# Performance work log

Measured on AMD Instinct MI355X. Metric: run time of the kernel, lower is better.

## Reference

```python
"""Hybrid streaming-encoder trunk: DEPTH post-norm (DeepNorm) residual layers, each with
(1) a parallel-head-group token mixer (GLA chunked gated linear attention group + short
gated depthwise-conv group) sharing one combined input projection and one output
projection, and (2) a PEER product-key single-neuron expert channel mixer. Both sub-layers
are modulated per sequence by a conditioning vector c through adaLN shift/scale/gate.
All token mixing is chunk-causal with CHUNK = 64.

Inputs:  x (BATCH, SEQ, D_MODEL) float32, c (BATCH, D_MODEL) float32, per-layer weights
         stacked on a leading DEPTH axis.
Output:  (BATCH, SEQ, D_MODEL).
"""
import jax, jax.numpy as jnp
from jax import lax
import numpy as np

D_MODEL = 2048
BATCH = 8
SEQ = 2048
DEPTH = 4

CHUNK = 64
MIX_WIDTH = D_MODEL
GLA_WIDTH = D_MODEL // 2
GLA_HEADS = 4
GLA_KEY_WIDTH = GLA_WIDTH // 2
GLA_DK = GLA_KEY_WIDTH // GLA_HEADS
GLA_DV = GLA_WIDTH // GLA_HEADS
GLA_GATE_RANK = 16
GLA_GATE_TAU = 16.0
CONV_WIDTH = MIX_WIDTH - GLA_WIDTH
CONV_K = 3
IN_PROJ_WIDTH = 2 * GLA_KEY_WIDTH + 2 * GLA_WIDTH + GLA_GATE_RANK + 3 * CONV_WIDTH
PEER_HEADS = 8
N_KEYS = 128
N_EXPERTS = N_KEYS * N_KEYS
PEER_TOPK = 16
PEER_QDIM = 256
PEER_HALF = PEER_QDIM // 2
PEER_TOKEN_BLOCK = 128
DEEPNORM_ALPHA = (2.0 * DEPTH) ** 0.25
DEEPNORM_BETA = (8.0 * DEPTH) ** -0.25
EPS = 1e-5


def layer_norm(x, g, b):
    xf = x.astype(jnp.float32)
    mu = jnp.mean(xf, axis=-1, keepdims=True)
    var = jnp.mean(jnp.square(xf - mu), axis=-1, keepdims=True)
    y = (xf - mu) * lax.rsqrt(var + EPS) * g.astype(jnp.float32) + b.astype(jnp.float32)
    return y.astype(x.dtype)


def rms_norm(x, g):
    xf = x.astype(jnp.float32)
    y = xf * lax.rsqrt(jnp.mean(jnp.square(xf), axis=-1, keepdims=True) + EPS) * g.astype(jnp.float32)
    return y.astype(x.dtype)


def gla_chunk_state(q, k, v, a_lr, w_gate2, b_gate):
    """Gated linear attention with low-rank data-dependent decay.
    State S (H, DK, DV): S <- diag(alpha_t) S + k_t v_t^T. Frames of chunk c read the state
    at the end of chunk c (own chunk + all earlier frames): o_i = q_i^T S_c.
    q, k: (B,S,GLA_KEY_WIDTH); v: (B,S,GLA_WIDTH); a_lr: (B,S,RANK). Returns (B,S,H,DV) f32."""
    bsz, seq, _ = q.shape
    nc = seq // CHUNK
    f32 = jnp.float32
    qf = q.astype(f32).reshape(bsz, nc, CHUNK, GLA_HEADS, GLA_DK) * (GLA_DK ** -0.5)
    kf = k.astype(f32).reshape(bsz, nc, CHUNK, GLA_HEADS, GLA_DK)
    vf = v.astype(f32).reshape(bsz, nc, CHUNK, GLA_HEADS, GLA_DV)
    gate_logit = jnp.einsum('bsr,rk->bsk', a_lr.astype(f32), w_gate2.astype(f32)) + b_gate.astype(f32)
    log_a = (jax.nn.log_sigmoid(gate_logit) / GLA_GATE_TAU).reshape(bsz, nc, CHUNK, GLA_HEADS, GLA_DK)
    cum = jnp.cumsum(log_a, axis=2)
    total = cum[:, :, -1]
    k_dec = kf * jnp.exp(total[:, :, None] - cum)

    def step(state, xs):
        dec, kc, vc, qc = xs
        state = jnp.exp(dec)[..., None] * state + jnp.einsum('blhk,blhv->bhkv', kc, vc)
        return state, jnp.einsum('blhk,bhkv->blhv', qc, state)

    xs = (jnp.moveaxis(total, 1, 0), jnp.moveaxis(k_dec, 1, 0),
          jnp.moveaxis(vf, 1, 0), jnp.moveaxis(qf, 1, 0))
    init = jnp.zeros((bsz, GLA_HEADS, GLA_DK, GLA_DV), f32)
    _, o = lax.scan(step, init, xs)
    return jnp.moveaxis(o, 0, 1).reshape(bsz, seq, GLA_HEADS, GLA_DV)


def token_mixer(h, w_in, w_gate2, b_gate, gla_norm_g, conv_w, conv_norm_g, w_out):
    """Parallel head groups: GLA group (4 heads, 1024 wide) + short gated conv group
    (1024 depthwise channels). One combined input projection, one output projection."""
    bsz, seq, _ = h.shape
    proj = jnp.einsum('bsd,de->bse', h, w_in)
    widths = [GLA_KEY_WIDTH, GLA_KEY_WIDTH, GLA_WIDTH, GLA_WIDTH, GLA_GATE_RANK,
              CONV_WIDTH, CONV_WIDTH, CONV_WIDTH]
    split_at = np.cumsum(widths)[:-1].tolist()
    q, k, v, r, a_lr, cb, cc, ch = jnp.split(proj, split_at, axis=-1)

    o = gla_chunk_state(q, k, v, a_lr, w_gate2, b_gate).astype(h.dtype)
    o = rms_norm(o, gla_norm_g) * jax.nn.silu(r.reshape(bsz, seq, GLA_HEADS, GLA_DV))
    y_gla = o.reshape(bsz, seq, GLA_WIDTH)

    u = cc * ch
    up = jnp.pad(u, ((0, 0), (CONV_K - 1, 0), (0, 0)))
    conv = conv_w[0] * up[:, :-2] + conv_w[1] * up[:, 1:-1] + conv_w[2] * up[:, 2:]
    y_conv = rms_norm(cb * conv, conv_norm_g)

    y = jnp.concatenate([y_gla, y_conv], axis=-1)
    return jnp.einsum('bse,ed->bsd', y, w_out)


def peer_ffn(h, wq, keys, u_tab, v_tab):
    """PEER: 8 retrieval heads, product keys (2 x N_KEYS sub-keys per head), top-16 per
    half -> 256 candidates -> top-16, softmax gates; expert e adds g_e * v_e * gelu(u_e . x)."""
    bsz, seq, dm = h.shape
    t = bsz * seq
    xt = h.reshape(t, dm)
    q = jnp.einsum('td,de->te', xt, wq).reshape(t, PEER_HEADS, 2, PEER_HALF)
    s = jnp.einsum('thpd,hpnd->thpn', q, keys).astype(jnp.float32)
    sv, si = lax.top_k(s, PEER_TOPK)
    cand = sv[:, :, 0, :, None] + sv[:, :, 1, None, :]
    cv, ci = lax.top_k(cand.reshape(t, PEER_HEADS, PEER_TOPK * PEER_TOPK), PEER_TOPK)
    e1 = jnp.take_along_axis(si[:, :, 0], ci // PEER_TOPK, axis=-1)
    e2 = jnp.take_along_axis(si[:, :, 1], ci % PEER_TOPK, axis=-1)
    experts = e1 * N_KEYS + e2
    gates = jax.nn.softmax(cv, axis=-1).astype(h.dtype)

    nb = t // PEER_TOKEN_BLOCK

    def block(args):
        xb, eb, gb = args
        a = jnp.einsum('thkd,td->thk', u_tab[eb], xb)
        return jnp.einsum('thk,thkd->td', gb * jax.nn.gelu(a), v_tab[eb])

    y = lax.map(block, (xt.reshape(nb, PEER_TOKEN_BLOCK, dm),
                        experts.reshape(nb, PEER_TOKEN_BLOCK, PEER_HEADS, PEER_TOPK),
                        gates.reshape(nb, PEER_TOKEN_BLOCK, PEER_HEADS, PEER_TOPK)))
    return y.reshape(bsz, seq, dm)


def setup_inputs(seed: int = 0) -> dict:
    key = jax.random.key(seed)
    ks = jax.random.split(key, 20)
    nrm = lambda k, shape, s: jax.random.normal(k, shape, jnp.float32) * s
    L, D = DEPTH, D_MODEL
    return {
        "x": nrm(ks[0], (BATCH, SEQ, D), 1.0),
        "c": nrm(ks[1], (BATCH, D), 1.0),
        "ada_w": nrm(ks[2], (L, D, 6 * D), 0.2 * D ** -0.5),
        "ada_b": nrm(ks[3], (L, 6 * D), 0.01),
        "w_in": nrm(ks[4], (L, D, IN_PROJ_WIDTH), D ** -0.5),
        "w_gate2": nrm(ks[5], (L, GLA_GATE_RANK, GLA_KEY_WIDTH), GLA_GATE_RANK ** -0.5),
        "b_gate": nrm(ks[6], (L, GLA_KEY_WIDTH), 0.1),
        "gla_norm_g": 1.0 + nrm(ks[7], (L, GLA_DV), 0.02),
        "conv_w": nrm(ks[8], (L, CONV_K, CONV_WIDTH), CONV_K ** -0.5),
        "conv_norm_g": 1.0 + nrm(ks[9], (L, CONV_WIDTH), 0.02),
        "w_out": nrm(ks[10], (L, MIX_WIDTH, D), DEEPNORM_BETA * MIX_WIDTH ** -0.5),
        "ln1_g": 1.0 + nrm(ks[11], (L, D), 0.02),
        "ln1_b": nrm(ks[12], (L, D), 0.02),
        "peer_wq": nrm(ks[13], (L, D, PEER_HEADS * PEER_QDIM), D ** -0.5),
        "peer_keys": nrm(ks[14], (L, PEER_HEADS, 2, N_KEYS, PEER_HALF), PEER_HALF ** -0.5),
        "peer_u": nrm(ks[15], (L, N_EXPERTS, D), D ** -0.5),
        "peer_v": nrm(ks[16], (L, N_EXPERTS, D), DEEPNORM_BETA * PEER_HEADS ** -0.5),
        "ln2_g": 1.0 + nrm(ks[17], (L, D), 0.02),
        "ln2_b": nrm(ks[18], (L, D), 0.02),
    }


def reference(x, c, ada_w, ada_b, w_in, w_gate2, b_gate, gla_norm_g, conv_w, conv_norm_g,
              w_out, ln1_g, ln1_b, peer_wq, peer_keys, peer_u, peer_v, ln2_g, ln2_b):
    c_act = jax.nn.silu(c)
    for l in range(DEPTH):
        mod = jnp.einsum('bd,de->be', c_act, ada_w[l]) + ada_b[l]
        sh1, sc1, g1, sh2, sc2, g2 = jnp.split(mod[:, None, :], 6, axis=-1)
        h = x * (1.0 + sc1) + sh1
        mix = token_mixer(h, w_in[l], w_gate2[l], b_gate[l], gla_norm_g[l], conv_w[l],
                          conv_norm_g[l], w_out[l])
        x = layer_norm(DEEPNORM_ALPHA * x + (1.0 + g1) * mix, ln1_g[l], ln1_b[l])
        h = x * (1.0 + sc2) + sh2
        ffn = peer_ffn(h, peer_wq[l], peer_keys[l], peer_u[l], peer_v[l])
        x = layer_norm(DEEPNORM_ALPHA * x + (1.0 + g2) * ffn, ln2_g[l], ln2_b[l])
    return x
```

## Files before the change

### kernel.hip

```cpp
#include <hip/hip_runtime.h>
#include <cstdio>
#include <cstdint>
namespace pg8 {
#define PG8_LAS __attribute__((address_space(3)))
typedef unsigned short bf16_t;
typedef short bf16x8 __attribute__((ext_vector_type(8)));
typedef float f32x4 __attribute__((ext_vector_type(4)));
typedef unsigned u32x4 __attribute__((ext_vector_type(4)));
constexpr int BM = 256, BK = 64, HALF = 128, HTB = HALF * BK * 2  , STAGE_BYTES = 8 * HTB, NXCD = 8, WGM = 8;

__host__ __device__ __forceinline__ int lds_byte(int r, int c) { const int st = (r >> 4) * 2 + (c >> 5), rr = r & 15, cc = c & 31, ob = rr * 64 + cc * 2; return st * 1024 + (ob ^ (((ob >> 9) & 1) << 5)); }
__host__ __device__ __forceinline__ void stage_rc(int b, int& R, int& C) { const int st = b / 1024, sb = b % 1024, swz = sb ^ (((sb >> 9) & 1) << 5); R = (st >> 1) * 16 + swz / 64; C = (st & 1) * 32 + (swz % 64) / 2; }
__host__ __device__ __forceinline__ int perm32(int rho) { const int n = rho >> 4, i = rho & 15; return 8 * (i >> 2) + 4 * n + (i & 3); }

struct Unit { int pm, pn; };
struct Gemm { const bf16_t* A; const bf16_t* Bt; int M, N, K; };

struct StaticOrder {
    int nM, nN, nwg, G, c;
    __host__ __device__ void init(int M, int N, int G_, int c_) { nM = M / BM; nN = N / BM; nwg = nM * nN; G = G_; c = c_; }
    __host__ __device__ bool next(int i, Unit& u) const {
        const long L = (long)i * G + c; if (L >= nwg) return false;
        int wgid = (int)L; { const int q = nwg / NXCD, r = nwg % NXCD, xcd = wgid % NXCD, off = wgid / NXCD; wgid = (xcd < r ? xcd * (q + 1) : r * (q + 1) + (xcd - r) * q) + off; }
        const int nig = WGM * nN, gid = wgid / nig, fm = gid * WGM, gsz = (nM - fm) < WGM ? (nM - fm) : WGM;
// ... 430 lines not shown
#pragma unroll
    for (int r = 0; r < 4; ++r) alr[(kh * 64 + 16 * mt + 4 * lq + r) * 16 + l15] = acc[r];
    __syncthreads();
    const int col = tid;
    float wg[16];
#pragma unroll
    for (int r = 0; r < 16; ++r) wg[r] = a.in[5][((size_t)l * RANK + r) * GKW + col];
    const float bgc = a.in[6][l * GKW + col];
    float tot = 0.f;
    for (int j = 0; j < 64; ++j) { float lg = bgc;
#pragma unroll
        for (int r4 = 0; r4 < 4; ++r4) { const f32x4 p = *(const LAS f32x4*)(alr + j * 16 + r4 * 4), q = *(const LAS f32x4*)(alr + (64 + j) * 16 + r4 * 4);
            lg += (p.x + q.x) * wg[r4 * 4] + (p.y + q.y) * wg[r4 * 4 + 1] + (p.z + q.z) * wg[r4 * 4 + 2] + (p.w + q.w) * wg[r4 * 4 + 3]; }
        tot += logsigmoid_f(lg) * (1.0f / 16.0f); }
    float run = 0.f;
    for (int j = 0; j < 64; ++j) { float lg = bgc;
#pragma unroll
        for (int r4 = 0; r4 < 4; ++r4) { const f32x4 p = *(const LAS f32x4*)(alr + j * 16 + r4 * 4), q = *(const LAS f32x4*)(alr + (64 + j) * 16 + r4 * 4);
            lg += (p.x + q.x) * wg[r4 * 4] + (p.y + q.y) * wg[r4 * 4 + 1] + (p.z + q.z) * wg[r4 * 4 + 2] + (p.w + q.w) * wg[r4 * 4 + 3]; }
        run += logsigmoid_f(lg) * (1.0f / 16.0f);
        Ebuf[(size_t)(t0 + j) * GKW + col] = __expf(tot - run); }
    dtot[(size_t)ch * GKW + col] = __expf(tot);
    __syncthreads();
}

__device__ __forceinline__ void gla_unit(const Args& a, LAS unsigned char* lds, int tid, int lane, int wave, int un) {
    const bf16* proj = (const bf16*)(a.ws + WS_PROJ); const float* Ebuf = (const float*)(a.ws + WS_E); const float* dtot = (const float*)(a.ws + WS_DTOT); float* ogla = (float*)(a.ws + WS_OGLA);
    const int dvs = un & 7, hh = (un >> 3) & 3, b = un >> 5;
    LAS bf16* kdT = (LAS bf16*)lds;
    LAS bf16* vT = (LAS bf16*)(lds + 18432);
    LAS bf16* ST = (LAS bf16*)(lds + 18432 + 4608);
    const int l15 = lane & 15, lq = lane >> 4, jl = tid >> 3, d16 = (tid & 7) * 16, dv4 = (tid & 7) * 4, jt = (wave & 3) * 16, dvt = (wave >> 2) * 16;
    f32x4 S0 = (f32x4){0.f, 0.f, 0.f, 0.f}, S1 = (f32x4){0.f, 0.f, 0.f, 0.f};
    v4u kn[2]; f32x4 en[4]; v2u vn; bf16x8 qn[4], qc[4]; f32x4 dn, dc;
#define GLA_LOAD(c) do { const int t0c = b * SEQ + (c) * 64; const bf16* pr = proj + (size_t)(t0c + jl) * NP; \
        kn[0] = *(const v4u*)(pr + PK + hh * 128 + d16); kn[1] = *(const v4u*)(pr + PK + hh * 128 + d16 + 8); \
        _Pragma("unroll") for (int i_ = 0; i_ < 4; ++i_) en[i_] = *(const f32x4*)(Ebuf + (size_t)(t0c + jl) * GKW + hh * 128 + d16 + 4 * i_); \
        vn = *(const v2u*)(pr + PV + hh * 256 + dvs * 32 + dv4); \
        _Pragma("unroll") for (int ks_ = 0; ks_ < 4; ++ks_) qn[ks_] = *(const bf16x8*)(proj + (size_t)(t0c + jt + l15) * NP + PQ + hh * 128 + 32 * ks_ + 8 * lq); \
        dn = *(const f32x4*)(dtot + (size_t)(b * NCH + (c)) * GKW + hh * 128 + 16 * wave + 4 * lq); } while (0)
#define GLA_PREP() do { \
        _Pragma("unroll") for (int i_ = 0; i_ < 16; ++i_) { const unsigned w_ = kn[i_ >> 3][(i_ & 7) >> 1]; const float kf_ = (i_ & 1) ? bfhi(w_) : bflo(w_); \
            kdT[(d16 + i_) * 72 + jl] = (bf16)(pk2(kf_ * en[i_ >> 2][i_ & 3], 0.f) & 0xffffu); } \
        _Pragma("unroll") for (int i_ = 0; i_ < 4; ++i_) { const unsigned w_ = vn[i_ >> 1]; vT[(dv4 + i_) * 72 + jl] = (bf16)((i_ & 1) ? (w_ >> 16) : (w_ & 0xffffu)); } \
        _Pragma("unroll") for (int ks_ = 0; ks_ < 4; ++ks_) qc[ks_] = qn[ks_]; \
        dc = dn; } while (0)
    GLA_LOAD(0); GLA_PREP();
    __syncthreads();
    for (int c = 0; c < NCH; ++c) {
        if (c + 1 < NCH) GLA_LOAD(c + 1);
        S0 = S0 * dc; S1 = S1 * dc;
#pragma unroll
        for (int ks = 0; ks < 2; ++ks) {
            const bf16x8 A = *(const LAS bf16x8*)(kdT + (16 * wave + l15) * 72 + 32 * ks + 8 * lq);
            const bf16x8 B0 = *(const LAS bf16x8*)(vT + l15 * 72 + 32 * ks + 8 * lq), B1 = *(const LAS bf16x8*)(vT + (16 + l15) * 72 + 32 * ks + 8 * lq);
            S0 = __builtin_amdgcn_mfma_f32_16x16x32_bf16(A, B0, S0, 0, 0, 0); S1 = __builtin_amdgcn_mfma_f32_16x16x32_bf16(A, B1, S1, 0, 0, 0); }
        { v2u w0, w1; w0.x = pk2(S0.x, S0.y); w0.y = pk2(S0.z, S0.w); w1.x = pk2(S1.x, S1.y); w1.y = pk2(S1.z, S1.w);
          *(LAS v2u*)(ST + l15 * 136 + 16 * wave + 4 * lq) = w0; *(LAS v2u*)(ST + (16 + l15) * 136 + 16 * wave + 4 * lq) = w1; }
        __syncthreads();
        f32x4 O = (f32x4){0.f, 0.f, 0.f, 0.f};
#pragma unroll
        for (int ks = 0; ks < 4; ++ks) { const bf16x8 A = *(const LAS bf16x8*)(ST + (dvt + l15) * 136 + 32 * ks + 8 * lq); O = __builtin_amdgcn_mfma_f32_16x16x32_bf16(A, qc[ks], O, 0, 0, 0); }
        *(f32x4*)(ogla + (size_t)(b * SEQ + c * 64 + jt + l15) * 1024 + hh * 256 + dvs * 32 + dvt + 4 * lq) = O * 0.08838834764831845f;
        if (c + 1 < NCH) GLA_PREP();
        __syncthreads();
    }
#undef GLA_LOAD
#undef GLA_PREP
}

__device__ __forceinline__ void unpack16(const v4u& p0, const v4u& p1, float (&o)[16]) {
#pragma unroll
    for (int j = 0; j < 4; ++j) { o[2 * j] = bflo(p0[j]); o[2 * j + 1] = bfhi(p0[j]); o[8 + 2 * j] = bflo(p1[j]); o[8 + 2 * j + 1] = bfhi(p1[j]); }
}
__device__ __forceinline__ void mixpost_chunk(const Args& a, int l, int lane, int wave, int ch) {
    const bf16* proj = (const bf16*)(a.ws + WS_PROJ); const float* ogla = (const float*)(a.ws + WS_OGLA); bf16* ybuf = (bf16*)(a.ws + WS_Y);
    const int c0 = 16 * lane, tfirst = ch * 64 + wave * 8, sfirst = tfirst % SEQ;
    float gn[16], cw0[16], cw1[16], cw2[16], cn[16], u1[16], u2[16];
#pragma unroll
    for (int i = 0; i < 16; ++i) { gn[i] = a.in[7][l * 256 + ((c0 + i) & 255)]; cw0[i] = a.in[8][(size_t)l * 3072 + c0 + i]; cw1[i] = a.in[8][(size_t)l * 3072 + 1024 + c0 + i];
        cw2[i] = a.in[8][(size_t)l * 3072 + 2048 + c0 + i]; cn[i] = a.in[9][l * 1024 + c0 + i]; u1[i] = 0.f; u2[i] = 0.f; }
    if (sfirst >= 2) {
        float cc[16], chh[16];
        { const bf16* pr = proj + (size_t)(tfirst - 2) * NP; unpack16(*(const v4u*)(pr + PCC + c0), *(const v4u*)(pr + PCC + c0 + 8), cc); unpack16(*(const v4u*)(pr + PCH + c0), *(const v4u*)(pr + PCH + c0 + 8), chh); }
#pragma unroll
        for (int i = 0; i < 16; ++i) u2[i] = cc[i] * chh[i];
        { const bf16* pr = proj + (size_t)(tfirst - 1) * NP; unpack16(*(const v4u*)(pr + PCC + c0), *(const v4u*)(pr + PCC + c0 + 8), cc); unpack16(*(const v4u*)(pr + PCH + c0), *(const v4u*)(pr + PCH + c0 + 8), chh); }
#pragma unroll
        for (int i = 0; i < 16; ++i) u1[i] = cc[i] * chh[i];
    }
    for (int it = 0; it < 8; ++it) { const int t = tfirst + it; const bf16* pr = proj + (size_t)t * NP;
        float o[16], r[16], cb[16], cc[16], chh[16];
#pragma unroll
        for (int j = 0; j < 4; ++j) { const f32x4 v = *(const f32x4*)(ogla + (size_t)t * 1024 + c0 + 4 * j); o[4 * j] = v.x; o[4 * j + 1] = v.y; o[4 * j + 2] = v.z; o[4 * j + 3] = v.w; }
        unpack16(*(const v4u*)(pr + PR + c0), *(const v4u*)(pr + PR + c0 + 8), r);
        unpack16(*(const v4u*)(pr + PCB + c0), *(const v4u*)(pr + PCB + c0 + 8), cb);
        unpack16(*(const v4u*)(pr + PCC + c0), *(const v4u*)(pr + PCC + c0 + 8), cc);
        unpack16(*(const v4u*)(pr + PCH + c0), *(const v4u*)(pr + PCH + c0 + 8), chh);
        float ss = 0.f;
#pragma unroll
        for (int i = 0; i < 16; ++i) ss += o[i] * o[i];
        ss += __shfl_xor(ss, 1); ss += __shfl_xor(ss, 2); ss += __shfl_xor(ss, 4); ss += __shfl_xor(ss, 8);
        const float rg = rsqrtf(ss * (1.0f / 256.f) + EPS);
        float val[16]; float s2 = 0.f;
#pragma unroll
        for (int i = 0; i < 16; ++i) { const float u0 = cc[i] * chh[i]; val[i] = cb[i] * (cw0[i] * u2[i] + cw1[i] * u1[i] + cw2[i] * u0); s2 += val[i] * val[i]; u2[i] = u1[i]; u1[i] = u0; }
        const float rc = rsqrtf(wave_sum(s2) * (1.0f / 1024.f) + EPS);
        v4u y0, y1, y2, y3;
#pragma unroll
        for (int j = 0; j < 4; ++j) {
            y0[j] = pk2(o[2 * j] * rg * gn[2 * j] * silu_f(r[2 * j]), o[2 * j + 1] * rg * gn[2 * j + 1] * silu_f(r[2 * j + 1]));
            y1[j] = pk2(o[8 + 2 * j] * rg * gn[8 + 2 * j] * silu_f(r[8 + 2 * j]), o[9 + 2 * j] * rg * gn[9 + 2 * j] * silu_f(r[9 + 2 * j]));
            y2[j] = pk2(val[2 * j] * rc * cn[2 * j], val[2 * j + 1] * rc * cn[2 * j + 1]);
            y3[j] = pk2(val[8 + 2 * j] * rc * cn[8 + 2 * j], val[9 + 2 * j] * rc * cn[9 + 2 * j]); }
        bf16* yr = ybuf + (size_t)t * D;
        *(v4u*)(yr + c0) = y0; *(v4u*)(yr + c0 + 8) = y1; *(v4u*)(yr + 1024 + c0) = y2; *(v4u*)(yr + 1024 + c0 + 8) = y3;
    }
}

__device__ __forceinline__ void ln1_chunk(const Args& a, int l, int lane, int wave, int ch) {
    const float* zbuf = (const float*)(a.ws + WS_Z); const float* mod = (const float*)(a.ws + WS_MOD);
    const int b = ch / NCH; const float* mb = mod + ((size_t)l * NB + b) * 6 * D;
    for (int it = 0; it < 8; ++it) { const int t = ch * 64 + wave * 8 + it;
        float z[32];
#pragma unroll
        for (int c = 0; c < 8; ++c) { const f32x4 v0 = *(const f32x4*)(zbuf + (size_t)t * D + (c * 64 + lane) * 4); z[c * 4] = v0.x; z[c * 4 + 1] = v0.y; z[c * 4 + 2] = v0.z; z[c * 4 + 3] = v0.w; }
        ln_tail(z, t, lane, a.in[11] + (size_t)l * D, a.in[12] + (size_t)l * D, (float*)(a.ws + WS_X1), mb + 3 * D, mb + 4 * D, (bf16*)(a.ws + WS_H2), a.ws + WS_HQ8, (float*)(a.ws + WS_HSC));
    }
}

template <int N> __device__ __forceinline__ void bitonic_sort_desc(float (&v)[N]) {
#pragma unroll
    for (int k = 2; k <= N; k <<= 1)
#pragma unroll
        for (int j = k >> 1; j > 0; j >>= 1)
#pragma unroll
            for (int i = 0; i < N; ++i) { const int p = i ^ j; if (p > i) { const bool desc = ((i & k) == 0); const float x = v[i], y = v[p]; const float mx = fmaxf(x, y), mn = fminf(x, y); v[i] = desc ? mx : mn; v[p] = desc ? mn : mx; } }
}
__device__ __forceinline__ void merge_top16(float (&x)[16], const float (&y)[16]) {
#pragma unroll
    for (int i = 0; i < 16; ++i) x[i] = fmaxf(x[i], y[15 - i]);
#pragma unroll
    for (int j = 8; j > 0; j >>= 1)
#pragma unroll
        for (int i = 0; i < 16; ++i) { const int p = i ^ j; if (p > i) { const float u = x[i], w = x[p]; x[i] = fmaxf(u, w); x[p] = fminf(u, w); } }
}
__device__ __forceinline__ void ce_desc(float& ka, int& pa, float& kb, int& pb) { const bool sw = kb > ka; const float k0 = sw ? kb : ka, k1 = sw ? ka : kb; const int p0 = sw ? pb : pa, p1 = sw ? pa : pb; ka = k0; pa = p0; kb = k1; pb = p1; }
__device__ __forceinline__ void bitonic_sort_desc_kp(float (&k)[16], int (&p)[16]) {
#pragma unroll
    for (int kk = 2; kk <= 16; kk <<= 1)
#pragma unroll
        for (int j = kk >> 1; j > 0; j >>= 1)
#pragma unroll
            for (int i = 0; i < 16; ++i) { const int q = i ^ j; if (q > i) { if ((i & kk) == 0) ce_desc(k[i], p[i], k[q], p[q]); else ce_desc(k[q], p[q], k[i], p[i]); } }
}
// ... 49 lines not shown
              w0[q4] = (__float_as_uint(sv[0][4 * q4]) & 127u) | ((__float_as_uint(sv[0][4 * q4 + 1]) & 127u) << 8) | ((__float_as_uint(sv[0][4 * q4 + 2]) & 127u) << 16) | ((__float_as_uint(sv[0][4 * q4 + 3]) & 127u) << 24);
              w1[q4] = (__float_as_uint(sv[1][4 * q4]) & 127u) | ((__float_as_uint(sv[1][4 * q4 + 1]) & 127u) << 8) | ((__float_as_uint(sv[1][4 * q4 + 2]) & 127u) << 16) | ((__float_as_uint(sv[1][4 * q4 + 3]) & 127u) << 24); }
          *(LAS v4u*)(idxb) = w0; *(LAS v4u*)(idxb + 16) = w1; }
        float ck[4][16];
#pragma unroll
        for (int s = 0; s < 64; ++s) {
            if (cand_i(s) >= 0) { const unsigned b0 = __float_as_uint(sv[0][cand_i(s) < 0 ? 0 : cand_i(s)]), b1 = __float_as_uint(sv[1][cand_j(s) < 0 ? 0 : cand_j(s)]);
                const float sum = __uint_as_float(b0 & 0xffffff80u) + __uint_as_float(b1 & 0xffffff80u);
                ck[s >> 4][s & 15] = __uint_as_float((__float_as_uint(sum) & 0xffffff00u) | (unsigned)((cand_i(s) < 0 ? 0 : cand_i(s)) * 16 + (cand_j(s) < 0 ? 0 : cand_j(s)))); }
            else ck[s >> 4][s & 15] = -3.0e38f; }
        bitonic_sort_desc<16>(ck[1]); bitonic_sort_desc<16>(ck[2]);
        merge_top16(ck[0], ck[1]); merge_top16(ck[2], ck[3]); merge_top16(ck[0], ck[2]);
        LDS_WAIT(); asm volatile("" ::: "memory");
        float ex[16]; int ce[16]; float den = 0.f;
        const float cmax = __uint_as_float(__float_as_uint(ck[0][0]) & 0xffffff00u);
#pragma unroll
        for (int i = 0; i < 16; ++i) { const unsigned bits = __float_as_uint(ck[0][i]); ex[i] = __expf(__uint_as_float(bits & 0xffffff00u) - cmax); den += ex[i];
            ce[i] = (int)idxb[(bits >> 4) & 15u] * 128 + (int)idxb[16 + (bits & 15u)]; }
        const float inv = 1.0f / den;
        if (l5 == 0) {
            const int base = (32 * tt + l31) * 128 + h * 16;
#pragma unroll
            for (int i4 = 0; i4 < 4; ++i4) { *(LAS v4u*)(eg_e + base + 4 * i4) = (v4u){(unsigned)ce[4 * i4], (unsigned)ce[4 * i4 + 1], (unsigned)ce[4 * i4 + 2], (unsigned)ce[4 * i4 + 3]};
                *(LAS f32x4*)(eg_g + base + 4 * i4) = (f32x4){ex[4 * i4] * inv, ex[4 * i4 + 1] * inv, ex[4 * i4 + 2] * inv, ex[4 * i4 + 3] * inv}; }
        }
        LDS_WAIT(); asm volatile("" ::: "memory");
    }
}

typedef unsigned char uc4 __attribute__((ext_vector_type(4)));
constexpr int NSLICE = 16, SLICE_SHIFT = 10;
__device__ __forceinline__ int sdot4i(unsigned w, unsigned x, int acc) { return __builtin_amdgcn_sdot4((int)w, (int)x, acc, false); }
__device__ __forceinline__ void fma_ub4(unsigned w, float s, float& y0, float& y1, float& y2, float& y3) { const uc4 b = __builtin_bit_cast(uc4, w); y0 += s * (float)b.x; y1 += s * (float)b.y; y2 += s * (float)b.z; y3 += s * (float)b.w; }
__device__ __forceinline__ float peer_v_rows(float (&y)[32], const unsigned char* vt, const LAS int* se, const LAS float* sw, int base, int n, int lane) {
    float wsum = 0.f;
    for (int k0 = 0; k0 < n; k0 += 8) {
        v4u rw[8][2];
#pragma unroll
        for (int k = 0; k < 8; ++k) if (k0 + k < n) { const int e = __builtin_amdgcn_readfirstlane(se[base + k0 + k]); const unsigned char* row = vt + (size_t)e * D;
            rw[k][0] = *(const v4u*)(row + lane * 16); rw[k][1] = *(const v4u*)(row + (64 + lane) * 16); }
#pragma unroll
        for (int k = 0; k < 8; ++k) if (k0 + k < n) { const float wk = sw[base + k0 + k]; wsum += wk;
#pragma unroll
            for (int c = 0; c < 2; ++c)
#pragma unroll
                for (int d = 0; d < 4; ++d) fma_ub4(rw[k][c][d], wk, y[(c * 4 + d) * 4], y[(c * 4 + d) * 4 + 1], y[(c * 4 + d) * 4 + 2], y[(c * 4 + d) * 4 + 3]); }
    }
    return wsum;
}
__device__ __forceinline__ void peer_tail(const Args& a, int l, int t, int lane, float (&y)[32], float wsum, const float* mb, const float* mbn, bool last) {
    const float* x1buf = (const float*)(a.ws + WS_X1);
    const float woff = 128.0f * wsum;
    float z[32];
#pragma unroll
    for (int c = 0; c < 8; ++c) { const int col = (c * 64 + lane) * 4;
        const f32x4 x0 = *(const f32x4*)(x1buf + (size_t)t * D + col), g0 = *(const f32x4*)(mb + 5 * D + col);
        z[c * 4] = ALPHA * x0.x + (1.f + g0.x) * (y[c * 4] - woff); z[c * 4 + 1] = ALPHA * x0.y + (1.f + g0.y) * (y[c * 4 + 1] - woff);
        z[c * 4 + 2] = ALPHA * x0.z + (1.f + g0.z) * (y[c * 4 + 2] - woff); z[c * 4 + 3] = ALPHA * x0.w + (1.f + g0.w) * (y[c * 4 + 3] - woff); }
    ln_tail(z, t, lane, a.in[17] + (size_t)l * D, a.in[18] + (size_t)l * D, last ? a.out : (float*)(a.ws + WS_X), mbn, mbn + D, last ? (bf16*)nullptr : (bf16*)(a.ws + WS_H), nullptr, nullptr);
}
__device__ __forceinline__ void peer_experts(const Args& a, int l, LAS unsigned char* lds, int lane, int wave, int ch) {
    const float* mod = (const float*)(a.ws + WS_MOD);
    const unsigned char* ut = a.ws + WS_UT + (size_t)l * NE * D; const unsigned char* vt = a.ws + WS_VT + (size_t)l * NE * D; const unsigned char* hq8 = a.ws + WS_HQ8;
    const float* su = (const float*)(a.ws + WS_SU) + (size_t)l * NE; const float* sv = (const float*)(a.ws + WS_SV) + (size_t)l * NE; const float* hsc = (const float*)(a.ws + WS_HSC);
    const LAS int* eg_e = (const LAS int*)lds; const LAS float* eg_g = (const LAS float*)(lds + 32768);
    LAS int* se = (LAS int*)(lds + 65536); LAS float* sw = (LAS float*)(lds + 98304); LAS int* soff = (LAS int*)(lds + LDSCTL_OFF + 256);
    const int b = ch / NCH; const bool last = (l == NL - 1);
    const float* mb = mod + ((size_t)l * NB + b) * 6 * D; const float* mbn = mod + ((size_t)(last ? l : l + 1) * NB + b) * 6 * D;
    const int b5 = (lane >> 5) & 1, b4 = (lane >> 4) & 1, b3 = (lane >> 3) & 1;
    for (int it = 0; it < 8; ++it) {
        const int tl = wave * 8 + it;
        const int e0 = eg_e[tl * 128 + lane], e1 = eg_e[tl * 128 + 64 + lane]; const float g0 = eg_g[tl * 128 + lane], g1 = eg_g[tl * 128 + 64 + lane];
        const int s0 = e0 >> SLICE_SHIFT, s1 = e1 >> SLICE_SHIFT;
        int run = 0, pos0 = 0, pos1 = 0;
#pragma unroll
        for (int s = 0; s < NSLICE; ++s) {
            const unsigned long long m0 = __ballot(s0 == s), m1 = __ballot(s1 == s);
            const int c0 = __popcll(m0), c1 = __popcll(m1);
            const int r0 = __builtin_amdgcn_mbcnt_hi((unsigned)(m0 >> 32), __builtin_amdgcn_mbcnt_lo((unsigned)m0, 0u)), r1 = __builtin_amdgcn_mbcnt_hi((unsigned)(m1 >> 32), __builtin_amdgcn_mbcnt_lo((unsigned)m1, 0u));
            if (s0 == s) pos0 = run + r0;
            if (s1 == s) pos1 = run + c0 + r1;
            if (lane == 0) soff[tl * 17 + s] = run;
            run += c0 + c1;
        }
        if (lane == 0) soff[tl * 17 + 16] = run;
        se[tl * 128 + pos0] = e0; sw[tl * 128 + pos0] = g0; se[tl * 128 + pos1] = e1; sw[tl * 128 + pos1] = g1;
    }
    LDS_WAIT(); asm volatile("" ::: "memory");
    for (int s = 0; s < NSLICE; ++s) {
        for (int it = 0; it < 8; ++it) {
            const int tl = wave * 8 + it, t = ch * 64 + tl;
            const int base = __builtin_amdgcn_readfirstlane(soff[tl * 17 + s]), n = __builtin_amdgcn_readfirstlane(soff[tl * 17 + s + 1]) - base;
            if (n <= 0) continue;
            const v4u hq0 = *(const v4u*)(hq8 + (size_t)t * D + lane * 16), hq1 = *(const v4u*)(hq8 + (size_t)t * D + (64 + lane) * 16);
            const float shs = hsc[t];
            for (int k0 = 0; k0 < n; k0 += 8) {
                v4u rw[8][2];
#pragma unroll
                for (int k = 0; k < 8; ++k) { if (k0 + k < n) { const int e = __builtin_amdgcn_readfirstlane(se[tl * 128 + base + k0 + k]); const unsigned char* row = ut + (size_t)e * D;
                        rw[k][0] = *(const v4u*)(row + lane * 16); rw[k][1] = *(const v4u*)(row + (64 + lane) * 16); }
                    else { rw[k][0] = (v4u){0u, 0u, 0u, 0u}; rw[k][1] = (v4u){0u, 0u, 0u, 0u}; } }
                float p[8];
#pragma unroll
                for (int k = 0; k < 8; ++k) { int acc = 0;
#pragma unroll
                    for (int d = 0; d < 4; ++d) { acc = sdot4i(rw[k][0][d], hq0[d], acc); acc = sdot4i(rw[k][1][d], hq1[d], acc); }
                    p[k] = (float)acc; }
                float q4[4], r2[2];
#pragma unroll
                for (int k = 0; k < 4; ++k) { const float send = b5 ? p[k] : p[k + 4], keep = b5 ? p[k + 4] : p[k]; q4[k] = keep + __shfl_xor(send, 32); }
#pragma unroll
                for (int k = 0; k < 2; ++k) { const float send = b4 ? q4[k] : q4[k + 2], keep = b4 ? q4[k + 2] : q4[k]; r2[k] = keep + __shfl_xor(send, 16); }
                float s1; { const float send = b3 ? r2[0] : r2[1], keep = b3 ? r2[1] : r2[0]; s1 = keep + __shfl_xor(send, 8); }
                s1 += __shfl_xor(s1, 4); s1 += __shfl_xor(s1, 2); s1 += __shfl_xor(s1, 1);
                const int slot = k0 + (lane >> 3); const bool valid = slot < n; const int idx = tl * 128 + base + (valid ? slot : 0);
                const int er = se[idx]; const float gt = sw[idx];
                const float wgt = gt * gelu_tanh_f(s1 * su[er] * shs) * sv[er];
                LDS_WAIT(); asm volatile("" ::: "memory");
                if (valid && (lane & 7) == 0) sw[idx] = wgt;
            }
        }
    }
    LDS_WAIT(); asm volatile("" ::: "memory");
    for (int sub = 0; sub < 4; ++sub) {
        const int tlA = wave * 8 + 2 * sub, tlB = tlA + 1;
        float yA[32], yB[32]; float wsA = 0.f, wsB = 0.f;
#pragma unroll
        for (int i = 0; i < 32; ++i) { yA[i] = 0.f; yB[i] = 0.f; }
        for (int s = 0; s < NSLICE; ++s) {
            { const int base = __builtin_amdgcn_readfirstlane(soff[tlA * 17 + s]), n = __builtin_amdgcn_readfirstlane(soff[tlA * 17 + s + 1]) - base;
              wsA += peer_v_rows(yA, vt, se + tlA * 128, sw + tlA * 128, base, n, lane); }
            { const int base = __builtin_amdgcn_readfirstlane(soff[tlB * 17 + s]), n = __builtin_amdgcn_readfirstlane(soff[tlB * 17 + s + 1]) - base;
              wsB += peer_v_rows(yB, vt, se + tlB * 128, sw + tlB * 128, base, n, lane); }
        }
        peer_tail(a, l, ch * 64 + tlA, lane, yA, wsA, mb, mbn, last);
        peer_tail(a, l, ch * 64 + tlB, lane, yB, wsB, mb, mbn, last);
    }
}

#ifndef MK_PER_PHASE
#define MK_PER_PHASE 0
#endif
__global__ void __launch_bounds__(NTHREADS, 2) mk_fwd(Args a) {
    extern __shared__ __attribute__((aligned(16))) unsigned char lds_raw[];
    LAS unsigned char* lds = (LAS unsigned char*)lds_raw;
    const int tid = threadIdx.x, lane = tid & 63, wave = __builtin_amdgcn_readfirstlane(tid >> 6), G = gridDim.x, bx = blockIdx.x;
    if (tid < 64) ((LAS unsigned*)(lds + LDSCTL_OFF))[tid] = 0u;
    __syncthreads();
    unsigned* ctl = (unsigned*)(a.ws + WS_CTL);
    XcdBarrier bar; bar.bar = ctl + CW_BAR; bar.x = 0; bar.st = nullptr;
    const bool use_bar = (a.ph_hi - a.ph_lo) > 1;
    if (use_bar) bar = xcd_barrier_post(ctl + CW_BAR, (volatile LAS unsigned*)(lds + LDSCTL_OFF));
    const int lo = a.ph_lo, hi = a.ph_hi;
#ifndef PH_MASK
#define PH_MASK 0x1ff
#endif
#define IN(k) (lo <= (k) && (k) < hi)
#define EN(b) ((PH_MASK >> (b)) & 1)
#ifndef REP_MASK
#define REP_MASK 0
#endif
#ifndef REP_EXTRA
#define REP_EXTRA 2
#endif
#define REPS(b) (1 + ((REP_MASK >> (b)) & 1) * REP_EXTRA)
#define REP_BEGIN(b) for (int rep_ = 0; rep_ < REPS(b); ++rep_) {
#define REP_END(b) if (rep_ + 1 < REPS(b)) xcd_barrier(bar); }
#define SEAM(k) do { if (IN((k) + 1)) xcd_barrier(bar); } while (0)
#define PHASE_IDS() int tidp = tid; asm volatile("" : "+v"(tidp)); const int lanep = tidp & 63, wavep = __builtin_amdgcn_readfirstlane(tidp >> 6); (void)lanep; (void)wavep
    if (EN(0) && IN(0)) { REP_BEGIN(0) PHASE_IDS(); ph_prologue_a(a, lds, tidp, lanep, wavep, bx, G); REP_END(0) SEAM(0); }
// ... 69 lines not shown
```

Baseline: 8.202 ms.

## Restructure PEER expert gather around column slices, double-buffer GLA chunk loads

The PEER expert stage stops sorting each token's experts by slice. It now has each lane group gather 16-byte column pieces of 16 expert rows at a time, double-buffered in registers, and reduces partial dot products with a butterfly shuffle into LDS accumulators. The V side does the same, writes the weighted output rows to a global scratch buffer, and the tail re-reads them after a fence. The GLA chunk loop is unrolled by two with ping-pong register prefetch buffers, and two small loops get unroll-2 pragmas. This trades higher register pressure and an extra global round trip for more memory-level parallelism and fewer serialized per-slice loops.

```diff
diff --git a/kernel.hip b/kernel.hip
--- a/kernel.hip
+++ b/kernel.hip
@@ -486,39 +486,45 @@
     LAS bf16* ST = (LAS bf16*)(lds + 18432 + 4608);
     const int l15 = lane & 15, lq = lane >> 4, jl = tid >> 3, d16 = (tid & 7) * 16, dv4 = (tid & 7) * 4, jt = (wave & 3) * 16, dvt = (wave >> 2) * 16;
     f32x4 S0 = (f32x4){0.f, 0.f, 0.f, 0.f}, S1 = (f32x4){0.f, 0.f, 0.f, 0.f};
-    v4u kn[2]; f32x4 en[4]; v2u vn; bf16x8 qn[4], qc[4]; f32x4 dn, dc;
-#define GLA_LOAD(c) do { const int t0c = b * SEQ + (c) * 64; const bf16* pr = proj + (size_t)(t0c + jl) * NP; \
+    v4u kn0[2], kn1[2]; f32x4 en0[4], en1[4]; v2u vn0, vn1; bf16x8 qn0[4], qn1[4], qc[4]; f32x4 dn0, dn1, dc;
+#define GLA_LOAD(c, kn, en, vn, qn, dn) do { const int t0c = b * SEQ + (c) * 64; const bf16* pr = proj + (size_t)(t0c + jl) * NP; \
         kn[0] = *(const v4u*)(pr + PK + hh * 128 + d16); kn[1] = *(const v4u*)(pr + PK + hh * 128 + d16 + 8); \
         _Pragma("unroll") for (int i_ = 0; i_ < 4; ++i_) en[i_] = *(const f32x4*)(Ebuf + (size_t)(t0c + jl) * GKW + hh * 128 + d16 + 4 * i_); \
         vn = *(const v2u*)(pr + PV + hh * 256 + dvs * 32 + dv4); \
         _Pragma("unroll") for (int ks_ = 0; ks_ < 4; ++ks_) qn[ks_] = *(const bf16x8*)(proj + (size_t)(t0c + jt + l15) * NP + PQ + hh * 128 + 32 * ks_ + 8 * lq); \
         dn = *(const f32x4*)(dtot + (size_t)(b * NCH + (c)) * GKW + hh * 128 + 16 * wave + 4 * lq); } while (0)
-#define GLA_PREP() do { \
+#define GLA_PREP(kn, en, vn, qn, dn) do { \
         _Pragma("unroll") for (int i_ = 0; i_ < 16; ++i_) { const unsigned w_ = kn[i_ >> 3][(i_ & 7) >> 1]; const float kf_ = (i_ & 1) ? bfhi(w_) : bflo(w_); \
             kdT[(d16 + i_) * 72 + jl] = (bf16)(pk2(kf_ * en[i_ >> 2][i_ & 3], 0.f) & 0xffffu); } \
         _Pragma("unroll") for (int i_ = 0; i_ < 4; ++i_) { const unsigned w_ = vn[i_ >> 1]; vT[(dv4 + i_) * 72 + jl] = (bf16)((i_ & 1) ? (w_ >> 16) : (w_ & 0xffffu)); } \
         _Pragma("unroll") for (int ks_ = 0; ks_ < 4; ++ks_) qc[ks_] = qn[ks_]; \
         dc = dn; } while (0)
-    GLA_LOAD(0); GLA_PREP();
+#define GLA_BODY(c) do { \
+        S0 = S0 * dc; S1 = S1 * dc; \
+        _Pragma("unroll") for (int ks = 0; ks < 2; ++ks) { \
+            const bf16x8 A_ = *(const LAS bf16x8*)(kdT + (16 * wave + l15) * 72 + 32 * ks + 8 * lq); \
+            const bf16x8 B0_ = *(const LAS bf16x8*)(vT + l15 * 72 + 32 * ks + 8 * lq), B1_ = *(const LAS bf16x8*)(vT + (16 + l15) * 72 + 32 * ks + 8 * lq); \
+            S0 = __builtin_amdgcn_mfma_f32_16x16x32_bf16(A_, B0_, S0, 0, 0, 0); S1 = __builtin_amdgcn_mfma_f32_16x16x32_bf16(A_, B1_, S1, 0, 0, 0); } \
+        { v2u w0_, w1_; w0_.x = pk2(S0.x, S0.y); w0_.y = pk2(S0.z, S0.w); w1_.x = pk2(S1.x, S1.y); w1_.y = pk2(S1.z, S1.w); \
+          *(LAS v2u*)(ST + l15 * 136 + 16 * wave + 4 * lq) = w0_; *(LAS v2u*)(ST + (16 + l15) * 136 + 16 * wave + 4 * lq) = w1_; } \
+        __syncthreads(); \
+        f32x4 O_ = (f32x4){0.f, 0.f, 0.f, 0.f}; \
+        _Pragma("unroll") for (int ks = 0; ks < 4; ++ks) { const bf16x8 A_ = *(const LAS bf16x8*)(ST + (dvt + l15) * 136 + 32 * ks + 8 * lq); O_ = __builtin_amdgcn_mfma_f32_16x16x32_bf16(A_, qc[ks], O_, 0, 0, 0); } \
+        *(f32x4*)(ogla + (size_t)(b * SEQ + (c) * 64 + jt + l15) * 1024 + hh * 256 + dvs * 32 + dvt + 4 * lq) = O_ * 0.08838834764831845f; } while (0)
+    GLA_LOAD(0, kn0, en0, vn0, qn0, dn0); GLA_LOAD(1, kn1, en1, vn1, qn1, dn1);
+    GLA_PREP(kn0, en0, vn0, qn0, dn0);
     __syncthreads();
-    for (int c = 0; c < NCH; ++c) {
-        if (c + 1 < NCH) GLA_LOAD(c + 1);
-        S0 = S0 * dc; S1 = S1 * dc;
-#pragma unroll
-        for (int ks = 0; ks < 2; ++ks) {
-            const bf16x8 A = *(const LAS bf16x8*)(kdT + (16 * wave + l15) * 72 + 32 * ks + 8 * lq);
-            const bf16x8 B0 = *(const LAS bf16x8*)(vT + l15 * 72 + 32 * ks + 8 * lq), B1 = *(const LAS bf16x8*)(vT + (16 + l15) * 72 + 32 * ks + 8 * lq);
-            S0 = __builtin_amdgcn_mfma_f32_16x16x32_bf16(A, B0, S0, 0, 0, 0); S1 = __builtin_amdgcn_mfma_f32_16x16x32_bf16(A, B1, S1, 0, 0, 0); }
-        { v2u w0, w1; w0.x = pk2(S0.x, S0.y); w0.y = pk2(S0.z, S0.w); w1.x = pk2(S1.x, S1.y); w1.y = pk2(S1.z, S1.w);
-          *(LAS v2u*)(ST + l15 * 136 + 16 * wave + 4 * lq) = w0; *(LAS v2u*)(ST + (16 + l15) * 136 + 16 * wave + 4 * lq) = w1; }
+    for (int c = 0; c < NCH; c += 2) {
+        if (c + 2 < NCH) GLA_LOAD(c + 2, kn0, en0, vn0, qn0, dn0);
+        GLA_BODY(c);
+        GLA_PREP(kn1, en1, vn1, qn1, dn1);
         __syncthreads();
-        f32x4 O = (f32x4){0.f, 0.f, 0.f, 0.f};
-#pragma unroll
-        for (int ks = 0; ks < 4; ++ks) { const bf16x8 A = *(const LAS bf16x8*)(ST + (dvt + l15) * 136 + 32 * ks + 8 * lq); O = __builtin_amdgcn_mfma_f32_16x16x32_bf16(A, qc[ks], O, 0, 0, 0); }
-        *(f32x4*)(ogla + (size_t)(b * SEQ + c * 64 + jt + l15) * 1024 + hh * 256 + dvs * 32 + dvt + 4 * lq) = O * 0.08838834764831845f;
-        if (c + 1 < NCH) GLA_PREP();
+        if (c + 3 < NCH) GLA_LOAD(c + 3, kn1, en1, vn1, qn1, dn1);
+        GLA_BODY(c + 1);
+        if (c + 2 < NCH) GLA_PREP(kn0, en0, vn0, qn0, dn0);
         __syncthreads();
     }
+#undef GLA_BODY
 #undef GLA_LOAD
 #undef GLA_PREP
 }
@@ -543,6 +549,7 @@
 #pragma unroll
         for (int i = 0; i < 16; ++i) u1[i] = cc[i] * chh[i];
     }
+#pragma unroll 2
     for (int it = 0; it < 8; ++it) { const int t = tfirst + it; const bf16* pr = proj + (size_t)t * NP;
         float o[16], r[16], cb[16], cc[16], chh[16];
 #pragma unroll
@@ -575,6 +582,7 @@
 __device__ __forceinline__ void ln1_chunk(const Args& a, int l, int lane, int wave, int ch) {
     const float* zbuf = (const float*)(a.ws + WS_Z); const float* mod = (const float*)(a.ws + WS_MOD);
     const int b = ch / NCH; const float* mb = mod + ((size_t)l * NB + b) * 6 * D;
+#pragma unroll 2
     for (int it = 0; it < 8; ++it) { const int t = ch * 64 + wave * 8 + it;
         float z[32];
 #pragma unroll
@@ -690,110 +698,98 @@
 constexpr int NSLICE = 16, SLICE_SHIFT = 10;
 __device__ __forceinline__ int sdot4i(unsigned w, unsigned x, int acc) { return __builtin_amdgcn_sdot4((int)w, (int)x, acc, false); }
 __device__ __forceinline__ void fma_ub4(unsigned w, float s, float& y0, float& y1, float& y2, float& y3) { const uc4 b = __builtin_bit_cast(uc4, w); y0 += s * (float)b.x; y1 += s * (float)b.y; y2 += s * (float)b.z; y3 += s * (float)b.w; }
-__device__ __forceinline__ float peer_v_rows(float (&y)[32], const unsigned char* vt, const LAS int* se, const LAS float* sw, int base, int n, int lane) {
-    float wsum = 0.f;
-    for (int k0 = 0; k0 < n; k0 += 8) {
-        v4u rw[8][2];
-#pragma unroll
-        for (int k = 0; k < 8; ++k) if (k0 + k < n) { const int e = __builtin_amdgcn_readfirstlane(se[base + k0 + k]); const unsigned char* row = vt + (size_t)e * D;
-            rw[k][0] = *(const v4u*)(row + lane * 16); rw[k][1] = *(const v4u*)(row + (64 + lane) * 16); }
-#pragma unroll
-        for (int k = 0; k < 8; ++k) if (k0 + k < n) { const float wk = sw[base + k0 + k]; wsum += wk;
-#pragma unroll
-            for (int c = 0; c < 2; ++c)
-#pragma unroll
-                for (int d = 0; d < 4; ++d) fma_ub4(rw[k][c][d], wk, y[(c * 4 + d) * 4], y[(c * 4 + d) * 4 + 1], y[(c * 4 + d) * 4 + 2], y[(c * 4 + d) * 4 + 3]); }
-    }
-    return wsum;
-}
-__device__ __forceinline__ void peer_tail(const Args& a, int l, int t, int lane, float (&y)[32], float wsum, const float* mb, const float* mbn, bool last) {
+__device__ __forceinline__ void peer_tail(const Args& a, int l, int t, int lane, const float* Yrow, const float* mb, const float* mbn, bool last) {
     const float* x1buf = (const float*)(a.ws + WS_X1);
-    const float woff = 128.0f * wsum;
     float z[32];
 #pragma unroll
-    for (int c = 0; c < 8; ++c) { const int col = (c * 64 + lane) * 4;
-        const f32x4 x0 = *(const f32x4*)(x1buf + (size_t)t * D + col), g0 = *(const f32x4*)(mb + 5 * D + col);
-        z[c * 4] = ALPHA * x0.x + (1.f + g0.x) * (y[c * 4] - woff); z[c * 4 + 1] = ALPHA * x0.y + (1.f + g0.y) * (y[c * 4 + 1] - woff);
-        z[c * 4 + 2] = ALPHA * x0.z + (1.f + g0.z) * (y[c * 4 + 2] - woff); z[c * 4 + 3] = ALPHA * x0.w + (1.f + g0.w) * (y[c * 4 + 3] - woff); }
+    for (int c = 0; c < 2; ++c)
+#pragma unroll
+        for (int k = 0; k < 4; ++k) { const int c8 = 4 * c + k, col = (c8 * 64 + lane) * 4;
+            const f32x4 yv = *(const f32x4*)(Yrow + (c * 64 + lane) * 16 + 4 * k), x0 = *(const f32x4*)(x1buf + (size_t)t * D + col), g0 = *(const f32x4*)(mb + 5 * D + col);
+            z[c8 * 4] = ALPHA * x0.x + (1.f + g0.x) * yv.x; z[c8 * 4 + 1] = ALPHA * x0.y + (1.f + g0.y) * yv.y; z[c8 * 4 + 2] = ALPHA * x0.z + (1.f + g0.z) * yv.z; z[c8 * 4 + 3] = ALPHA * x0.w + (1.f + g0.w) * yv.w; }
     ln_tail(z, t, lane, a.in[17] + (size_t)l * D, a.in[18] + (size_t)l * D, last ? a.out : (float*)(a.ws + WS_X), mbn, mbn + D, last ? (bf16*)nullptr : (bf16*)(a.ws + WS_H), nullptr, nullptr);
 }
-__device__ __forceinline__ void peer_experts(const Args& a, int l, LAS unsigned char* lds, int lane, int wave, int ch) {
+template <class TT, int M> __device__ __forceinline__ void treduce16(TT (&v)[16], int lane) {
+    const bool c0 = (lane & M) != 0, c1 = (lane & (2 * M)) != 0, c2 = (lane & (4 * M)) != 0;
+#pragma unroll
+    for (int m = 0; m < 8; ++m) { const TT keep = c0 ? v[2 * m + 1] : v[2 * m], send = c0 ? v[2 * m] : v[2 * m + 1]; v[m] = keep + __shfl_xor(send, M); }
+#pragma unroll
+    for (int m = 0; m < 4; ++m) { const TT keep = c1 ? v[2 * m + 1] : v[2 * m], send = c1 ? v[2 * m] : v[2 * m + 1]; v[m] = keep + __shfl_xor(send, 2 * M); }
+#pragma unroll
+    for (int m = 0; m < 2; ++m) { const TT keep = c2 ? v[2 * m + 1] : v[2 * m], send = c2 ? v[2 * m] : v[2 * m + 1]; v[m] = keep + __shfl_xor(send, 4 * M); }
+}
+__device__ __forceinline__ void peer_experts(const Args& a, int l, LAS unsigned char* lds, int lane0, int wave, int ch) {
     const float* mod = (const float*)(a.ws + WS_MOD);
     const unsigned char* ut = a.ws + WS_UT + (size_t)l * NE * D; const unsigned char* vt = a.ws + WS_VT + (size_t)l * NE * D; const unsigned char* hq8 = a.ws + WS_HQ8;
     const float* su = (const float*)(a.ws + WS_SU) + (size_t)l * NE; const float* sv = (const float*)(a.ws + WS_SV) + (size_t)l * NE; const float* hsc = (const float*)(a.ws + WS_HSC);
-    const LAS int* eg_e = (const LAS int*)lds; const LAS float* eg_g = (const LAS float*)(lds + 32768);
-    LAS int* se = (LAS int*)(lds + 65536); LAS float* sw = (LAS float*)(lds + 98304); LAS int* soff = (LAS int*)(lds + LDSCTL_OFF + 256);
+    float* Ybuf = (float*)(a.ws + WS_Z);
+    const LAS int* eg_e = (const LAS int*)lds; LAS float* sw = (LAS float*)(lds + 32768);
+    LAS int* apart = (LAS int*)(lds + 65536); LAS float* wtotl = (LAS float*)(lds + LDSCTL_OFF + 256);
     const int b = ch / NCH; const bool last = (l == NL - 1);
     const float* mb = mod + ((size_t)l * NB + b) * 6 * D; const float* mbn = mod + ((size_t)(last ? l : l + 1) * NB + b) * 6 * D;
-    const int b5 = (lane >> 5) & 1, b4 = (lane >> 4) & 1, b3 = (lane >> 3) & 1;
-    for (int it = 0; it < 8; ++it) {
-        const int tl = wave * 8 + it;
-        const int e0 = eg_e[tl * 128 + lane], e1 = eg_e[tl * 128 + 64 + lane]; const float g0 = eg_g[tl * 128 + lane], g1 = eg_g[tl * 128 + 64 + lane];
-        const int s0 = e0 >> SLICE_SHIFT, s1 = e1 >> SLICE_SHIFT;
-        int run = 0, pos0 = 0, pos1 = 0;
-#pragma unroll
-        for (int s = 0; s < NSLICE; ++s) {
-            const unsigned long long m0 = __ballot(s0 == s), m1 = __ballot(s1 == s);
-            const int c0 = __popcll(m0), c1 = __popcll(m1);
-            const int r0 = __builtin_amdgcn_mbcnt_hi((unsigned)(m0 >> 32), __builtin_amdgcn_mbcnt_lo((unsigned)m0, 0u)), r1 = __builtin_amdgcn_mbcnt_hi((unsigned)(m1 >> 32), __builtin_amdgcn_mbcnt_lo((unsigned)m1, 0u));
-            if (s0 == s) pos0 = run + r0;
-            if (s1 == s) pos1 = run + c0 + r1;
-            if (lane == 0) soff[tl * 17 + s] = run;
-            run += c0 + c1;
-        }
-        if (lane == 0) soff[tl * 17 + 16] = run;
-        se[tl * 128 + pos0] = e0; sw[tl * 128 + pos0] = g0; se[tl * 128 + pos1] = e1; sw[tl * 128 + pos1] = g1;
-    }
+    const int tlw = wave * 8;
+    { const int lane = lane0;
+#pragma unroll
+      for (int i = 0; i < 16; ++i) apart[tlw * 128 + i * 64 + lane] = 0; }
     LDS_WAIT(); asm volatile("" ::: "memory");
-    for (int s = 0; s < NSLICE; ++s) {
-        for (int it = 0; it < 8; ++it) {
-            const int tl = wave * 8 + it, t = ch * 64 + tl;
-            const int base = __builtin_amdgcn_readfirstlane(soff[tl * 17 + s]), n = __builtin_amdgcn_readfirstlane(soff[tl * 17 + s + 1]) - base;
-            if (n <= 0) continue;
-            const v4u hq0 = *(const v4u*)(hq8 + (size_t)t * D + lane * 16), hq1 = *(const v4u*)(hq8 + (size_t)t * D + (64 + lane) * 16);
-            const float shs = hsc[t];
-            for (int k0 = 0; k0 < n; k0 += 8) {
-                v4u rw[8][2];
-#pragma unroll
-                for (int k = 0; k < 8; ++k) { if (k0 + k < n) { const int e = __builtin_amdgcn_readfirstlane(se[tl * 128 + base + k0 + k]); const unsigned char* row = ut + (size_t)e * D;
-                        rw[k][0] = *(const v4u*)(row + lane * 16); rw[k][1] = *(const v4u*)(row + (64 + lane) * 16); }
-                    else { rw[k][0] = (v4u){0u, 0u, 0u, 0u}; rw[k][1] = (v4u){0u, 0u, 0u, 0u}; } }
-                float p[8];
-#pragma unroll
-                for (int k = 0; k < 8; ++k) { int acc = 0;
-#pragma unroll
-                    for (int d = 0; d < 4; ++d) { acc = sdot4i(rw[k][0][d], hq0[d], acc); acc = sdot4i(rw[k][1][d], hq1[d], acc); }
-                    p[k] = (float)acc; }
-                float q4[4], r2[2];
-#pragma unroll
-                for (int k = 0; k < 4; ++k) { const float send = b5 ? p[k] : p[k + 4], keep = b5 ? p[k + 4] : p[k]; q4[k] = keep + __shfl_xor(send, 32); }
-#pragma unroll
-                for (int k = 0; k < 2; ++k) { const float send = b4 ? q4[k] : q4[k + 2], keep = b4 ? q4[k + 2] : q4[k]; r2[k] = keep + __shfl_xor(send, 16); }
-                float s1; { const float send = b3 ? r2[0] : r2[1], keep = b3 ? r2[1] : r2[0]; s1 = keep + __shfl_xor(send, 8); }
-                s1 += __shfl_xor(s1, 4); s1 += __shfl_xor(s1, 2); s1 += __shfl_xor(s1, 1);
-                const int slot = k0 + (lane >> 3); const bool valid = slot < n; const int idx = tl * 128 + base + (valid ? slot : 0);
-                const int er = se[idx]; const float gt = sw[idx];
-                const float wgt = gt * gelu_tanh_f(s1 * su[er] * shs) * sv[er];
-                LDS_WAIT(); asm volatile("" ::: "memory");
-                if (valid && (lane & 7) == 0) sw[idx] = wgt;
-            }
-        }
-    }
-    LDS_WAIT(); asm volatile("" ::: "memory");
-    for (int sub = 0; sub < 4; ++sub) {
-        const int tlA = wave * 8 + 2 * sub, tlB = tlA + 1;
-        float yA[32], yB[32]; float wsA = 0.f, wsB = 0.f;
-#pragma unroll
-        for (int i = 0; i < 32; ++i) { yA[i] = 0.f; yB[i] = 0.f; }
-        for (int s = 0; s < NSLICE; ++s) {
-            { const int base = __builtin_amdgcn_readfirstlane(soff[tlA * 17 + s]), n = __builtin_amdgcn_readfirstlane(soff[tlA * 17 + s + 1]) - base;
-              wsA += peer_v_rows(yA, vt, se + tlA * 128, sw + tlA * 128, base, n, lane); }
-            { const int base = __builtin_amdgcn_readfirstlane(soff[tlB * 17 + s]), n = __builtin_amdgcn_readfirstlane(soff[tlB * 17 + s + 1]) - base;
-              wsB += peer_v_rows(yB, vt, se + tlB * 128, sw + tlB * 128, base, n, lane); }
-        }
-        peer_tail(a, l, ch * 64 + tlA, lane, yA, wsA, mb, mbn, last);
-        peer_tail(a, l, ch * 64 + tlB, lane, yB, wsB, mb, mbn, last);
-    }
+    {
+        int laneL = lane0; asm volatile("" : "+v"(laneL)); const int lane = laneL;
+        const int g = lane >> 3, l7 = lane & 7;
+        v4u bufA[16], bufB[16], hA, hB;
+#define CU_LOAD(buf, hh_, idx_) do { const int cs_ = (idx_) >> 3, tl_ = tlw + ((idx_) & 7); const unsigned coff_ = (unsigned)(cs_ * 128 + l7 * 16); \
+            hh_ = *(const v4u*)(hq8 + (size_t)(ch * 64 + tl_) * D + coff_); \
+            _Pragma("unroll") for (int i_ = 0; i_ < 16; ++i_) { const unsigned e_ = (unsigned)eg_e[tl_ * 128 + 8 * i_ + g]; buf[i_] = *(const v4u*)(ut + (size_t)(e_ * 2048u + coff_)); } } while (0)
+#define CU_COMP(buf, hh_, idx_) do { const int tl_ = tlw + ((idx_) & 7); int acc_[16]; \
+            _Pragma("unroll") for (int i_ = 0; i_ < 16; ++i_) { int s_ = 0; _Pragma("unroll") for (int q_ = 0; q_ < 4; ++q_) s_ = sdot4i(buf[i_][q_], hh_[q_], s_); acc_[i_] = s_; } \
+            treduce16<int, 1>(acc_, lane); \
+            apart[tl_ * 128 + 8 * l7 + g] += acc_[0]; apart[tl_ * 128 + 8 * (8 + l7) + g] += acc_[1]; } while (0)
+        CU_LOAD(bufA, hA, 0);
+        for (int idx = 0; idx < 128; idx += 2) {
+            CU_LOAD(bufB, hB, idx + 1);
+            CU_COMP(bufA, hA, idx);
+            if (idx + 2 < 128) CU_LOAD(bufA, hA, idx + 2);
+            CU_COMP(bufB, hB, idx + 1);
+        }
+#undef CU_LOAD
+#undef CU_COMP
+        LDS_WAIT(); asm volatile("" ::: "memory");
+        for (int it = 0; it < 8; ++it) { const int tl = tlw + it; const float shs = hsc[ch * 64 + tl];
+            const int e0 = eg_e[tl * 128 + lane], e1 = eg_e[tl * 128 + 64 + lane];
+            const float w0 = sw[tl * 128 + lane] * gelu_tanh_f((float)apart[tl * 128 + lane] * su[e0] * shs) * sv[e0];
+            const float w1 = sw[tl * 128 + 64 + lane] * gelu_tanh_f((float)apart[tl * 128 + 64 + lane] * su[e1] * shs) * sv[e1];
+            sw[tl * 128 + lane] = w0; sw[tl * 128 + 64 + lane] = w1;
+            const float ws = wave_sum(w0 + w1);
+            if (lane == 0) wtotl[tl] = ws; }
+        LDS_WAIT(); asm volatile("" ::: "memory");
+    }
+    {
+        int laneL = lane0; asm volatile("" : "+v"(laneL)); const int lane = laneL;
+        const int g = lane >> 3, l7 = lane & 7;
+        v4u bufA[16], bufB[16];
+#define CV_LOAD(buf, idx_) do { const int cs_ = (idx_) >> 3, tl_ = tlw + ((idx_) & 7); const unsigned coff_ = (unsigned)(cs_ * 128 + l7 * 16); \
+            _Pragma("unroll") for (int i_ = 0; i_ < 16; ++i_) { const unsigned e_ = (unsigned)eg_e[tl_ * 128 + 8 * i_ + g]; buf[i_] = *(const v4u*)(vt + (size_t)(e_ * 2048u + coff_)); } } while (0)
+#define CV_COMP(buf, idx_) do { const int cs_ = (idx_) >> 3, tl_ = tlw + ((idx_) & 7); float y_[16]; \
+            _Pragma("unroll") for (int q_ = 0; q_ < 16; ++q_) y_[q_] = 0.f; \
+            _Pragma("unroll") for (int i_ = 0; i_ < 16; ++i_) { const float wr_ = sw[tl_ * 128 + 8 * i_ + g]; \
+                _Pragma("unroll") for (int q_ = 0; q_ < 4; ++q_) fma_ub4(buf[i_][q_], wr_, y_[4 * q_], y_[4 * q_ + 1], y_[4 * q_ + 2], y_[4 * q_ + 3]); } \
+            treduce16<float, 8>(y_, lane); \
+            const float woff_ = 128.0f * wtotl[tl_]; float* yr_ = Ybuf + (size_t)(ch * 64 + tl_) * D + cs_ * 128 + l7 * 16 + g; \
+            yr_[0] = y_[0] - woff_; yr_[8] = y_[1] - woff_; } while (0)
+        CV_LOAD(bufA, 0);
+        for (int idx = 0; idx < 128; idx += 2) {
+            CV_LOAD(bufB, idx + 1);
+            CV_COMP(bufA, idx);
+            if (idx + 2 < 128) CV_LOAD(bufA, idx + 2);
+            CV_COMP(bufB, idx + 1);
+        }
+#undef CV_LOAD
+#undef CV_COMP
+    }
+    asm volatile("s_waitcnt vmcnt(0)" ::: "memory");
+    __builtin_amdgcn_fence(__ATOMIC_ACQUIRE, "agent");
+    asm volatile("s_waitcnt vmcnt(0)" ::: "memory");
+    for (int it = 0; it < 8; ++it) { int laneT = lane0; asm volatile("" : "+v"(laneT)); const int t = ch * 64 + tlw + it;
+        peer_tail(a, l, t, laneT, Ybuf + (size_t)t * D, mb, mbn, last); }
 }
 
 #ifndef MK_PER_PHASE
```

After: 7.418 ms. -9.6%, faster.
